# Performance work log

Hardware: AMD Instinct MI355X
Metric: run time of the kernel (lower is better)

The kernel has to match this reference:

```python
import math
import jax, jax.numpy as jnp
from jax import lax
import numpy as np

D_MODEL = 2048
BATCH = 2
SEQ = 16384
DEPTH = 2

S5_WIDTH = D_MODEL // 4
S5_GROUP = 16
S5_GROUPS = S5_WIDTH // S5_GROUP
S5_STATE = 64
HEAD_DIM = 64
ATTN_HEADS = 8
ATTN_KV_HEADS = 2
ATTN_WIDTH = ATTN_HEADS * HEAD_DIM
IDX_HEADS = 4
IDX_DIM = 64
TOPK_MAX = 256
Q_BLOCK = 128
SSD_WIDTH = D_MODEL // 2
SSD_HEAD_DIM = 64
SSD_HEADS = SSD_WIDTH // SSD_HEAD_DIM
SSD_GROUPS = 2
SSD_STATE = 128
SSD_CONV = 4
SSD_CHUNK = 128
SSD_XBC = SSD_WIDTH + 2 * SSD_GROUPS * SSD_STATE
MEM_LEN = 256
MEM_HEADS = 4
MEM_WIDTH = MEM_HEADS * HEAD_DIM
N_BRANCH = 4
ROPE_THETA = 500000.0
ROPE_DIM = HEAD_DIM // 4
DEEPNORM_ALPHA = (2 * DEPTH) ** 0.25
DEEPNORM_BETA = (8 * DEPTH) ** -0.25
LN_EPS = 1e-5
RMS_EPS = 1e-5

SPLITS = (
    ('s5_u', S5_WIDTH), ('s5_z', S5_WIDTH),
    ('att_q', ATTN_WIDTH), ('att_k', ATTN_KV_HEADS * HEAD_DIM), ('att_v', ATTN_KV_HEADS * HEAD_DIM), ('att_z', ATTN_WIDTH),
    ('idx_q', IDX_HEADS * IDX_DIM), ('idx_k', IDX_DIM), ('idx_w', IDX_HEADS),
    ('ssd_z', SSD_WIDTH), ('ssd_xbc', SSD_XBC), ('ssd_dt', SSD_HEADS),
    ('mem_q', MEM_WIDTH), ('mem_z', MEM_WIDTH),
    ('gates', N_BRANCH * D_MODEL),
)
IN_WIDTH = sum(w for _, w in SPLITS)


def split_columns(h):
    offs = np.cumsum([w for _, w in SPLITS])[:-1].tolist()
    return dict(zip([n for n, _ in SPLITS], jnp.split(h, offs, axis=-1)))


def layer_norm(x, g, b):
    xf = x.astype(jnp.float32)
    mu = jnp.mean(xf, -1, keepdims=True)
    var = jnp.mean(jnp.square(xf - mu), -1, keepdims=True)
    return ((xf - mu) * lax.rsqrt(var + LN_EPS) * g + b).astype(x.dtype)


def partial_rope(x, pos):
    half = ROPE_DIM // 2
    inv = ROPE_THETA ** (-jnp.arange(half, dtype=jnp.float32) * 2.0 / ROPE_DIM)
    ang = pos.astype(jnp.float32)[:, :, None, None] * inv
    cos, sin = jnp.cos(ang), jnp.sin(ang)
    xr = x[..., :ROPE_DIM].astype(jnp.float32)
    x1, x2 = xr[..., :half], xr[..., half:]
    rot = jnp.concatenate([x1 * cos - x2 * sin, x2 * cos + x1 * sin], -1).astype(x.dtype)
    return jnp.concatenate([rot, x[..., ROPE_DIM:]], -1)


def _complex_affine_combine(e1, e2):
    a1r, a1i, b1r, b1i = e1
    a2r, a2i, b2r, b2i = e2
    ar = a2r * a1r - a2i * a1i
    ai = a2r * a1i + a2i * a1r
    br = a2r * b1r - a2i * b1i + b2r
    bi = a2r * b1i + a2i * b1r + b2i
    return (ar, ai, br, bi)


def s5_mixer(u, lam_re, lam_im, log_dt, b_re, b_im, c_re, c_im, d_skip, w_glu, b_glu):
    bsz, L, _ = u.shape
    f32 = jnp.float32
    uf = u.reshape(bsz, L, S5_GROUPS, S5_GROUP).astype(f32)
    dt = jnp.exp(log_dt.astype(f32))[:, None]
    lr, li = lam_re.astype(f32), lam_im.astype(f32)
    mag = jnp.exp(lr * dt)
    ar, ai = mag * jnp.cos(li * dt), mag * jnp.sin(li * dt)
    den = lr * lr + li * li
    nr, ni = ar - 1.0, ai
    fr, fi = (nr * lr + ni * li) / den, (ni * lr - nr * li) / den
    bbr = fr[..., None] * b_re - fi[..., None] * b_im
    bbi = fr[..., None] * b_im + fi[..., None] * b_re
    bu_r = jnp.einsum('blgh,gph->blgp', uf, bbr.astype(f32))
    bu_i = jnp.einsum('blgh,gph->blgp', uf, bbi.astype(f32))
    a_r = jnp.broadcast_to(ar, bu_r.shape)
    a_i = jnp.broadcast_to(ai, bu_r.shape)
    _, _, s_r, s_i = lax.associative_scan(_complex_affine_combine, (a_r, a_i, bu_r, bu_i), axis=1)
    y = (jnp.einsum('blgp,ghp->blgh', s_r, c_re.astype(f32))
         - jnp.einsum('blgp,ghp->blgh', s_i, c_im.astype(f32))
         + d_skip.astype(f32) * uf)
    y = jax.nn.gelu(y.reshape(bsz, L, S5_WIDTH))
    y = y * jax.nn.sigmoid(y @ w_glu.astype(f32) + b_glu.astype(f32))
    return y.astype(u.dtype)


def dsa_attention(q, k, v, qi, ki, wi):
    bsz, L = q.shape[:2]
    f32 = jnp.float32
    topk = min(TOPK_MAX, L // 4)
    nb = L // Q_BLOCK
    grp = ATTN_HEADS // ATTN_KV_HEADS
    key_pos = jnp.arange(L)
    kif = ki.astype(f32)

    def blockify(t):
        return jnp.moveaxis(t.reshape((bsz, nb, Q_BLOCK) + t.shape[2:]), 1, 0)

    def block(args):
        qb, qib, wib, start = args
        qpos = start + jnp.arange(Q_BLOCK)
        visible = key_pos[None, :] <= qpos[:, None]
        s = jax.nn.relu(jnp.einsum('bqhd,bsd->bqhs', qib.astype(f32), kif))
        score = jnp.einsum('bqhs,bqh->bqs', s, wib.astype(f32))
        score = jnp.where(visible[None], score, -jnp.inf)
        _, sel = lax.top_k(score, topk)
        valid = sel <= qpos[None, :, None]
        kg = jax.vmap(lambda kk, ii: kk[ii])(k, sel)
        vg = jax.vmap(lambda vv, ii: vv[ii])(v, sel)
        qg = qb.reshape(bsz, Q_BLOCK, ATTN_KV_HEADS, grp, HEAD_DIM)
        logits = jnp.einsum('bqgjd,bqkgd->bqgjk', qg, kg).astype(f32) * (HEAD_DIM ** -0.5)
        logits = jnp.where(valid[:, :, None, None, :], logits, -jnp.inf)
        p = jax.nn.softmax(logits, axis=-1).astype(vg.dtype)
        o = jnp.einsum('bqgjk,bqkgd->bqgjd', p, vg)
        return o.reshape(bsz, Q_BLOCK, ATTN_WIDTH)

    starts = jnp.arange(nb) * Q_BLOCK
    out = lax.map(block, (blockify(q), blockify(qi), blockify(wi), starts))
    return jnp.moveaxis(out, 0, 1).reshape(bsz, L, ATTN_WIDTH)


def causal_depthwise_conv(x, w, b):
    y = lax.conv_general_dilated(x, w[:, None, :].astype(x.dtype), window_strides=(1,),
                                 padding=[(SSD_CONV - 1, 0)], dimension_numbers=('NWC', 'WIO', 'NWC'),
                                 feature_group_count=x.shape[-1])
    return y + b


def ssd_mixer(z, xbc, dt_raw, conv_w, conv_b, dt_bias, a_log, d_skip, norm_g):
    bsz, L, _ = xbc.shape
    f32 = jnp.float32
    hpg = SSD_HEADS // SSD_GROUPS
    nc = L // SSD_CHUNK
    xbc = jax.nn.silu(causal_depthwise_conv(xbc, conv_w, conv_b))
    xs, bm, cm = jnp.split(xbc, [SSD_WIDTH, SSD_WIDTH + SSD_GROUPS * SSD_STATE], axis=-1)
    x5 = xs.reshape(bsz, nc, SSD_CHUNK, SSD_GROUPS, hpg, SSD_HEAD_DIM).astype(f32)
    bm = bm.reshape(bsz, nc, SSD_CHUNK, SSD_GROUPS, SSD_STATE).astype(f32)
    cm = cm.reshape(bsz, nc, SSD_CHUNK, SSD_GROUPS, SSD_STATE).astype(f32)
    dt = jax.nn.softplus(dt_raw.astype(f32) + dt_bias.astype(f32))
    dt = dt.reshape(bsz, nc, SSD_CHUNK, SSD_GROUPS, hpg)
    a = -jnp.exp(a_log.astype(f32)).reshape(SSD_GROUPS, hpg)
    acs = jnp.cumsum(jnp.moveaxis(dt * a, 2, -1), axis=-1)
    xdt = x5 * dt[..., None]
    idx = jnp.arange(SSD_CHUNK)
    causal = idx[:, None] >= idx[None, :]
    seg = acs[..., :, None] - acs[..., None, :]
    lmat = jnp.exp(jnp.where(causal, seg, -jnp.inf))
    cb = jnp.einsum('bclgn,bcsgn->bcgls', cm, bm)
    y_diag = jnp.einsum('bcgls,bcgjls,bcsgjp->bclgjp', cb, lmat, xdt)
    decay_states = jnp.exp(acs[..., -1:] - acs)
    states = jnp.einsum('bclgn,bcgjl,bclgjp->bcgjpn', bm, decay_states, xdt)
    chunk_decay = jnp.exp(acs[..., -1])

    def step(h, inp):
        st, dec = inp
        return h * dec[..., None, None] + st, h

    h0 = jnp.zeros_like(states[:, 0])
    _, prev = lax.scan(step, h0, (jnp.moveaxis(states, 1, 0), jnp.moveaxis(chunk_decay, 1, 0)))
    prev = jnp.moveaxis(prev, 0, 1)
    y_off = jnp.einsum('bclgn,bcgjpn,bcgjl->bclgjp', cm, prev, jnp.exp(acs))
    y = y_diag + y_off + x5 * d_skip.astype(f32).reshape(SSD_GROUPS, hpg)[..., None]
    y = y.reshape(bsz, L, SSD_WIDTH) * jax.nn.silu(z.astype(f32))
    yg = y.reshape(bsz, L, SSD_GROUPS, SSD_WIDTH // SSD_GROUPS)
    yg = yg * lax.rsqrt(jnp.mean(yg * yg, -1, keepdims=True) + RMS_EPS)
    return (yg.reshape(bsz, L, SSD_WIDTH) * norm_g.astype(f32)).astype(z.dtype)


def memory_attention(q, k, v):
    logits = jnp.einsum('blhd,bmhd->bhlm', q, k).astype(jnp.float32) * (HEAD_DIM ** -0.5)
    p = jax.nn.softmax(logits, axis=-1).astype(v.dtype)
    return jnp.einsum('bhlm,bmhd->blhd', p, v)


def nrm(k, shape, scale):
    return jax.random.normal(k, shape, jnp.float32) * scale


def setup_inputs(seed: int = 0) -> dict:
    key = jax.random.key(seed)
    ks = list(jax.random.split(key, 32))
    nd = DEPTH
    G, P, H = S5_GROUPS, S5_STATE, S5_GROUP
    x = nrm(ks[0], (BATCH, SEQ, D_MODEL), 1.0)
    mem = nrm(ks[1], (BATCH, MEM_LEN, D_MODEL), 1.0)
    positions = (jax.random.randint(ks[2], (BATCH, 1), 0, 4096) + jnp.arange(SEQ)[None, :]).astype(jnp.int32)
    w_in = nrm(ks[3], (nd, D_MODEL, IN_WIDTH), D_MODEL ** -0.5)
    b_gate = nrm(ks[4], (nd, N_BRANCH * D_MODEL), 0.02)
    s5_lam_re = -0.5 + nrm(ks[5], (nd, G, P), 0.01)
    s5_lam_im = math.pi * jnp.arange(P, dtype=jnp.float32) + nrm(ks[6], (nd, G, P), 0.01)
    s5_log_dt = jax.random.uniform(ks[7], (nd, G), jnp.float32, math.log(1e-3), math.log(1e-1))
    s5_b_re = nrm(ks[8], (nd, G, P, H), (2 * H) ** -0.5)
    s5_b_im = nrm(ks[9], (nd, G, P, H), (2 * H) ** -0.5)
    s5_c_re = nrm(ks[10], (nd, G, H, P), (2 * P) ** -0.5)
    s5_c_im = nrm(ks[11], (nd, G, H, P), (2 * P) ** -0.5)
    s5_d = nrm(ks[12], (nd, G, H), 1.0)
    s5_w_glu = nrm(ks[13], (nd, S5_WIDTH, S5_WIDTH), S5_WIDTH ** -0.5)
    s5_b_glu = nrm(ks[14], (nd, S5_WIDTH), 0.02)
    ssd_conv_w = nrm(ks[15], (nd, SSD_CONV, SSD_XBC), SSD_CONV ** -0.5)
# ... rest of the reference not shown
```

## Files before the change

kernel.hip:

```cpp
#include <hip/hip_runtime.h>
#include <hip/hip_cooperative_groups.h>
#include <cstdio>
#include <cmath>
namespace cg = cooperative_groups;

#ifndef MK_COOP
#define MK_COOP 1
#endif
#ifndef PROBE_MASK
#define PROBE_MASK 0
#endif

typedef unsigned short bf;
typedef short bf16x8 __attribute__((ext_vector_type(8)));
typedef float f32x16 __attribute__((ext_vector_type(16)));
typedef float f32x4 __attribute__((ext_vector_type(4)));

#define TT 32768
#define LSEQ 16384
#define DM 2048
#define INW 13908
#define PW 5760
#define C_S5U 0
#define C_S5Z 512
#define C_ATQ 1024
#define C_ATK 1536
#define C_ATV 1664
#define C_ATZ 1792
#define C_IDQ 2304
#define C_IDK 2560
#define C_IDW 2624
#define C_SSZ 2640
#define C_XBC 3664
#define C_SDT 5200
#define C_MEQ 5216
#define C_MEZ 5472
#define YW 2304
#define Y_S5 0
#define Y_ATT 512
#define Y_SSD 1024
#define Y_MEM 2048
#define CAP 448

struct Params {
  const float *x, *mem; const int* pos;
  const float *w_in, *b_gate, *lam_re, *lam_im, *log_dt, *b_re, *b_im, *c_re, *c_im, *s5_d, *w_glu, *b_glu,
      *conv_w, *conv_b, *dt_bias, *a_log, *ssd_d, *norm_g, *mem_w_kv, *w_br_s5, *w_br_attn, *w_br_ssd, *w_br_mem,
      *w_out, *ln_g, *ln_b;
  float* out;
  bf *WinT, *WbrT, *WoutT, *WgluT, *WmemT, *memb, *xb, *P, *Y, *YG, *KIF, *MK, *MVT, *CM, *KVC, *GS;
  float *ST, *CS, *END, *CD, *SB, *SA;
  float inv[8];
};

__device__ __forceinline__ float ozero() { float z = 0.f; asm volatile("" : "+v"(z)); return z; }
__device__ __forceinline__ int otid_full() { int t = threadIdx.x; asm volatile("" : "+v"(t)); return t; }
__device__ __forceinline__ int otid() { return otid_full() & 255; }
#define HB (otid_full() >> 8)
#define VB ((int)blockIdx.x * 2 + HB)
#define G2 ((int)gridDim.x * 2)
__device__ __forceinline__ float bf2f(bf v) { return __uint_as_float(((unsigned)v) << 16); }
__device__ __forceinline__ float bflo(unsigned u) { return __uint_as_float(u << 16); }
__device__ __forceinline__ float bfhi(unsigned u) { return __uint_as_float(u & 0xFFFF0000u); }
__device__ __forceinline__ unsigned pk2(float lo, float hi) {
  unsigned r; asm("v_cvt_pk_bf16_f32 %0, %1, %2" : "=v"(r) : "v"(lo), "v"(hi)); return r;
}
__device__ __forceinline__ bf f2bf(float f) { return (bf)(pk2(f, 0.f) & 0xFFFFu); }
__device__ __forceinline__ float sigmoidf_(float x) { return 1.f / (1.f + __expf(-x)); }
__device__ __forceinline__ float siluf_(float x) { return x / (1.f + __expf(-x)); }
__device__ __forceinline__ float geluf_(float x) {
  float u = 0.7978845608028654f * (x + 0.044715f * x * x * x);
  float t = 1.f - 2.f / (1.f + __expf(2.f * u));
  return 0.5f * x * (1.f + t);
}
__device__ __forceinline__ f32x16 mfma32(bf16x8 a, bf16x8 b, f32x16 c) { return __builtin_amdgcn_mfma_f32_32x32x16_bf16(a, b, c, 0, 0, 0); }
__device__ __forceinline__ f32x4 mfma16(bf16x8 a, bf16x8 b, f32x4 c) { return __builtin_amdgcn_mfma_f32_16x16x32_bf16(a, b, c, 0, 0, 0); }

__device__ __forceinline__ bool tile_map(int L, int nMt, int nNt, int SM, int SN, int& tm, int& tn) {
  int per = SM * SN; int x = L & 7; int jj = L >> 3; int sl = jj / per; int j = jj - sl * per; int S = sl * 8 + x;
  int nSn = nNt / SN; int NS = (nMt / SM) * nSn;
  if (S >= NS) return false;
  int mg = S / nSn, ng = S - mg * nSn;
  tm = mg * SM + j / SN; tn = ng * SN + j % SN; return true;
}

typedef unsigned u32x4 __attribute__((ext_vector_type(4)));
struct GStage { u32x4 a0, a1, b0, b1; };
#define G_LOAD(S, ko) { S.a0 = *(const u32x4*)(ga + (ko)); S.a1 = *(const u32x4*)(ga + a64 + (ko)); S.b0 = *(const u32x4*)(gb + (ko)); S.b1 = *(const u32x4*)(gb + b64 + (ko)); }
#define G_WRITE(S, base) { *(u32x4*)(sA + (base) + woff) = S.a0; *(u32x4*)(sA + (base) + woff + 5120) = S.a1; *(u32x4*)(sB + (base) + woff) = S.b0; *(u32x4*)(sB + (base) + woff + 5120) = S.b1; }
#define G_ITER(kt, cur, S)                                                          \
  {                                                                                 \
    _Pragma("unroll") for (int ks = 0; ks < 2; ks++) {                              \
      bf16x8 a0 = *(const bf16x8*)(sA + (cur) + aoff + ks * 32);                    \
      bf16x8 a1 = *(const bf16x8*)(sA + (cur) + aoff + 2560 + ks * 32);             \
      bf16x8 b0 = *(const bf16x8*)(sB + (cur) + boff + ks * 32);                    \
      bf16x8 b1 = *(const bf16x8*)(sB + (cur) + boff + 2560 + ks * 32);             \
      acc[0][0] = mfma32(b0, a0, acc[0][0]);                                        \
      acc[0][1] = mfma32(b1, a0, acc[0][1]);                                        \
      acc[1][0] = mfma32(b0, a1, acc[1][0]);                                        \
      acc[1][1] = mfma32(b1, a1, acc[1][1]);                                        \
    }                                                                               \
    if ((kt) + 1 < nk) {                                                            \
      G_WRITE(S, 10240 - (cur))                                                     \
      if ((kt) + 1 + D < nk) G_LOAD(S, ((kt) + 1 + D) * 32)                         \
    }                                                                               \
    __syncthreads();                                                                \
  }
template <int D>
__device__ __forceinline__ void gemm_acc(const bf* __restrict__ A, int lda, const bf* __restrict__ Bt, int ldb, int K,
                                         f32x16 (&acc)[2][2], char* sm) {
  const int tid = otid(), lane = tid & 63, w = tid >> 6, wr = w >> 1, wc = w & 1, r32 = lane & 31, h5 = lane >> 5;
// ... 95 lines not shown
  { const char* a1 = cA + (size_t)(nt - 1) * kstep;
    G8_LDB(B0, 0, 0); G8_LDA(At, 0, 0); G8_STAGE(G8_OSA(1, 1), a1 + hstepA, voffA);
    G8_BAR; G8_WAIT_L(0); G8_MMA(0, 0, At, B0); G8_BAR;
    G8_LDB(B1, 0, 1); G8_BAR; G8_WAIT_L(0); G8_MMA(0, 1, At, B1); G8_BAR;
    G8_LDA(At, 0, 1); G8_WAIT_V(4); G8_BAR; G8_WAIT_L(0); G8_MMA(1, 0, At, B0); G8_MMA(1, 1, At, B1); G8_BAR; }
  { G8_LDB(B0, 1, 0); G8_LDA(At, 1, 0); G8_WAIT_V(2); G8_BAR; G8_WAIT_L(0); G8_MMA(0, 0, At, B0); G8_BAR;
    G8_LDB(B1, 1, 1); G8_WAIT_V(0); G8_BAR; G8_WAIT_L(0); G8_MMA(0, 1, At, B1); G8_BAR;
    G8_LDA(At, 1, 1); G8_BAR; G8_WAIT_L(0); G8_MMA(1, 0, At, B0); G8_MMA(1, 1, At, B1); G8_BAR; }
  if (wr == 0) G8_BAR;
}
#define ZERO_ACC8(a) { float z_ = 0.f; asm volatile("" : "+v"(z_)); _Pragma("unroll") for (int i_ = 0; i_ < 2; i_++) _Pragma("unroll") for (int j_ = 0; j_ < 2; j_++) _Pragma("unroll") for (int m_ = 0; m_ < 4; m_++) _Pragma("unroll") for (int n_ = 0; n_ < 2; n_++) a[i_][j_][m_][n_] = (f32x4){z_, z_, z_, z_}; }
__device__ __forceinline__ bool tile_order(int L, int nM, int nN, int& pm, int& pn) {
  const int nwg = nM * nN; if (L >= nwg) return false;
  int wgid = L; { const int q = nwg / 8, r = nwg % 8, xcd = wgid % 8, off = wgid / 8; wgid = (xcd < r ? xcd * (q + 1) : r * (q + 1) + (xcd - r) * q) + off; }
  const int nig = 8 * nN, gid = wgid / nig, fm = gid * 8, gsz = (nM - fm) < 8 ? (nM - fm) : 8;
  pm = fm + ((wgid % nig) % gsz); pn = (wgid % nig) / gsz; return true;
}

__device__ __forceinline__ void transpose_tile(const float* __restrict__ src, int R, int C, bf* __restrict__ dst, int ldd, int off, int tile, bf* sm) {
  const int tilesC = (C + 63) >> 6;
  const int tr = tile / tilesC, tc = tile - tr * tilesC;
  const int r0 = tr * 64, c0 = tc * 64;
  const int tid = otid();
#pragma unroll
  for (int i = 0; i < 4; i++) {
    int r = (tid >> 4) + 16 * i; int c = (tid & 15) * 4;
    const float zt_ = ozero(); float4 v = make_float4(zt_, zt_, zt_, zt_);
    if (c0 + c < C) v = *(const float4*)(src + (size_t)(r0 + r) * C + c0 + c);
    sm[(c + 0) * 66 + r] = f2bf(v.x); sm[(c + 1) * 66 + r] = f2bf(v.y);
    sm[(c + 2) * 66 + r] = f2bf(v.z); sm[(c + 3) * 66 + r] = f2bf(v.w);
  }
  __syncthreads();
  {
    int c = tid >> 2, ch = (tid & 3) * 16;
    if (c0 + c < C) {
      unsigned wv[8];
#pragma unroll
      for (int k = 0; k < 8; k++) wv[k] = *(const unsigned*)(sm + c * 66 + ch + 2 * k);
      bf* d = dst + (size_t)(c0 + c) * ldd + off + r0 + ch;
      *(uint4*)d = make_uint4(wv[0], wv[1], wv[2], wv[3]);
      *(uint4*)(d + 8) = make_uint4(wv[4], wv[5], wv[6], wv[7]);
    }
  }
  __syncthreads();
}

__device__ __forceinline__ bool try_tr(int& t, const float* src, int R, int C, bf* dst, int ldd, int off, bf* sm) {
  int nt = (R >> 6) * ((C + 63) >> 6);
  if (t < nt) { transpose_tile(src, R, C, dst, ldd, off, t, sm); return true; }
  t -= nt; return false;
}

__device__ __forceinline__ void phase0(const Params& p, char* smc) {
  bf* sm = (bf*)(smc + HB * 65536);
  const int perLayer = 32 * 218 + 256 + 256 + 512 + 128 + 1024 + 64 + 256;
  for (int task = VB; task < 2 * perLayer; task += G2) {
    int layer = task / perLayer; int t = task - layer * perLayer;
    bf* WbrL = p.WbrT + (size_t)layer * 2048 * YW;
    if (try_tr(t, p.w_in + (size_t)layer * DM * INW, 2048, INW, p.WinT + (size_t)layer * INW * 2048, 2048, 0, sm)) continue;
    if (try_tr(t, p.w_br_s5 + (size_t)layer * 512 * 2048, 512, 2048, WbrL, YW, 0, sm)) continue;
    if (try_tr(t, p.w_br_attn + (size_t)layer * 512 * 2048, 512, 2048, WbrL, YW, 512, sm)) continue;
    if (try_tr(t, p.w_br_ssd + (size_t)layer * 1024 * 2048, 1024, 2048, WbrL, YW, 1024, sm)) continue;
    if (try_tr(t, p.w_br_mem + (size_t)layer * 256 * 2048, 256, 2048, WbrL, YW, 2048, sm)) continue;
    if (try_tr(t, p.w_out + (size_t)layer * 2048 * 2048, 2048, 2048, p.WoutT + (size_t)layer * 2048 * 2048, 2048, 0, sm)) continue;
    if (try_tr(t, p.w_glu + (size_t)layer * 512 * 512, 512, 512, p.WgluT + (size_t)layer * 512 * 512, 512, 0, sm)) continue;
    if (try_tr(t, p.mem_w_kv + (size_t)layer * 2048 * 512, 2048, 512, p.WmemT + (size_t)layer * 512 * 2048, 2048, 0, sm)) continue;
  }
  const size_t gtid = (size_t)blockIdx.x * 512 + otid_full(), gstr = (size_t)gridDim.x * 512;
  for (size_t i = gtid; i < (size_t)TT * DM / 8; i += gstr) {
    float4 a = *(const float4*)(p.x + i * 8), b = *(const float4*)(p.x + i * 8 + 4);
    *(uint4*)(p.xb + i * 8) = make_uint4(pk2(a.x, a.y), pk2(a.z, a.w), pk2(b.x, b.y), pk2(b.z, b.w));
  }
  for (size_t i = gtid; i < (size_t)512 * DM / 8; i += gstr) {
    float4 a = *(const float4*)(p.mem + i * 8), b = *(const float4*)(p.mem + i * 8 + 4);
    *(uint4*)(p.memb + i * 8) = make_uint4(pk2(a.x, a.y), pk2(a.z, a.w), pk2(b.x, b.y), pk2(b.z, b.w));
  }
  for (size_t i = gtid; i < (size_t)TT; i += gstr) {
    const float ps = (float)p.pos[i];
#pragma unroll
    for (int j = 0; j < 8; j++) {
      float ang = ps * p.inv[j];
      float s, c; sincosf(ang, &s, &c);
      p.CS[i * 16 + j] = c; p.CS[i * 16 + 8 + j] = s;
    }
  }
  for (size_t i = gtid; i < 2 * 32 * 64; i += gstr) {
    int pp = (int)(i & 63), g = (int)((i >> 6) & 31), layer = (int)(i >> 11);
    float dt = expf(p.log_dt[layer * 32 + g]);
    float lr = p.lam_re[i], li = p.lam_im[i];
    float mag = expf(lr * dt);
    float sn, cs; sincosf(li * dt, &sn, &cs);
    float ar = mag * cs, ai = mag * sn;
    float den = lr * lr + li * li;
    float nr = ar - 1.f, ni = ai;
    float fr = (nr * lr + ni * li) / den, fi = (ni * lr - nr * li) / den;
    float* sb = p.SB + i * 32;
    const float* bre = p.b_re + i * 16; const float* bim = p.b_im + i * 16;
    for (int h = 0; h < 16; h++) {
      float br = bre[h], bi = bim[h];
      sb[h] = fr * br - fi * bi; sb[16 + h] = fr * bi + fi * br;
    }
    float pr = ar, pi = ai;
    for (int k = 0; k < 7; k++) { float nr2 = pr * pr - pi * pi, ni2 = 2.f * pr * pi; pr = nr2; pi = ni2; }
    p.SA[i * 4 + 0] = ar; p.SA[i * 4 + 1] = ai; p.SA[i * 4 + 2] = pr; p.SA[i * 4 + 3] = pi;
    for (int h = 0; h < 16; h++) {
      size_t ci = ((size_t)(layer * 32 + g) * 16 + h);
      p.CM[ci * 128 + pp] = f2bf(p.c_re[ci * 64 + pp]);
// ... 490 lines not shown
    const float z_ = ozero(); f32x4 acc = {z_, z_, z_, z_};
    acc = mfma16(a0, qf[0], acc); acc = mfma16(a1, qf[1], acc);
    st[kb] = acc * 0.125f;
  }
  float mx = -3.0e38f;
#pragma unroll
  for (int kb = 0; kb < 16; kb++)
#pragma unroll
    for (int r = 0; r < 4; r++) mx = fmaxf(mx, st[kb][r]);
  mx = fmaxf(mx, __shfl_xor(mx, 16)); mx = fmaxf(mx, __shfl_xor(mx, 32));
  float sum = 0.f;
#pragma unroll
  for (int kb = 0; kb < 16; kb++)
#pragma unroll
    for (int r = 0; r < 4; r++) { float e = __expf(st[kb][r] - mx); st[kb][r] = e; sum += e; }
  sum += __shfl_xor(sum, 16); sum += __shfl_xor(sum, 32);
  const float rinv = 1.f / sum;
  f32x4 o[4];
#pragma unroll
  for (int mb = 0; mb < 4; mb++) { const float z_ = ozero(); o[mb] = (f32x4){z_, z_, z_, z_}; }
#pragma unroll
  for (int k2 = 0; k2 < 8; k2++) {
    bf16x8 pf;
    unsigned q0 = pk2(st[2 * k2][0], st[2 * k2][1]), q1 = pk2(st[2 * k2][2], st[2 * k2][3]);
    unsigned q2 = pk2(st[2 * k2 + 1][0], st[2 * k2 + 1][1]), q3 = pk2(st[2 * k2 + 1][2], st[2 * k2 + 1][3]);
    pf[0] = (short)(q0 & 0xFFFF); pf[1] = (short)(q0 >> 16); pf[2] = (short)(q1 & 0xFFFF); pf[3] = (short)(q1 >> 16);
    pf[4] = (short)(q2 & 0xFFFF); pf[5] = (short)(q2 >> 16); pf[6] = (short)(q3 & 0xFFFF); pf[7] = (short)(q3 >> 16);
#pragma unroll
    for (int mb = 0; mb < 4; mb++) {
      const bf* vp = mvt + (size_t)(16 * mb + n16) * 256 + 32 * k2 + 4 * kq;
      uint2 v0 = *(const uint2*)vp, v1 = *(const uint2*)(vp + 16);
      bf16x8 af;
      af[0] = (short)(v0.x & 0xFFFF); af[1] = (short)(v0.x >> 16); af[2] = (short)(v0.y & 0xFFFF); af[3] = (short)(v0.y >> 16);
      af[4] = (short)(v1.x & 0xFFFF); af[5] = (short)(v1.x >> 16); af[6] = (short)(v1.y & 0xFFFF); af[7] = (short)(v1.y >> 16);
      o[mb] = mfma16(af, pf, o[mb]);
    }
  }
  const size_t tok = tok0 + n16;
#pragma unroll
  for (int mb = 0; mb < 4; mb++) {
    const int d = 16 * mb + 4 * kq;
    uint2 zz = *(const uint2*)(p.P + tok * PW + C_MEZ + h * 64 + d);
    float v0 = o[mb][0] * rinv * siluf_(bflo(zz.x)), v1 = o[mb][1] * rinv * siluf_(bfhi(zz.x));
    float v2 = o[mb][2] * rinv * siluf_(bflo(zz.y)), v3 = o[mb][3] * rinv * siluf_(bfhi(zz.y));
    *(uint2*)(p.Y + tok * YW + Y_MEM + h * 64 + d) = make_uint2(pk2(v0, v1), pk2(v2, v3));
  }
}

__device__ __forceinline__ void dsa_wave(const Params& p, int rank, char* sm) {
  const int tid = otid(), lane = tid & 63, w = tid >> 6, r32 = lane & 31, h5 = lane >> 5;
  const int b = rank & 1, qg = 2047 - (rank >> 1), l0 = qg * 8;
  const size_t tokb = (size_t)b * LSEQ;
  unsigned* cand = (unsigned*)(sm + w * (8 * CAP * 4));
  bf* Pb = (bf*)(sm + 4 * 8 * CAP * 4 + w * 2048);
  bf16x8 aq[4];
  {
    const bf* qp = p.P + (tokb + l0 + (r32 >> 2)) * PW + C_IDQ + (r32 & 3) * 64 + 8 * h5;
#pragma unroll
    for (int ks = 0; ks < 4; ks++) aq[ks] = *(const bf16x8*)(qp + ks * 16);
  }
  float wv[4][4]; int ql[4];
#pragma unroll
  for (int g = 0; g < 4; g++) {
    ql[g] = l0 + 2 * g + h5;
    uint2 u = *(const uint2*)(p.P + (tokb + ql[g]) * PW + C_IDW);
    wv[g][0] = bflo(u.x) * 0.0625f; wv[g][1] = bfhi(u.x) * 0.0625f; wv[g][2] = bflo(u.y) * 0.0625f; wv[g][3] = bfhi(u.y) * 0.0625f;
  }
  unsigned Tg[4] = {0u, 0u, 0u, 0u};
  unsigned Tq = 0u; int cntv = 0;
  const int ntile = (l0 + 7) / 32 + 1;
  const bf* kif = p.KIF + (size_t)b * 512 * 2048 + lane * 8;
  bf16x8 bk[4];
#pragma unroll
  for (int ks = 0; ks < 4; ks++) bk[ks] = *(const bf16x8*)(kif + ks * 512);
  const unsigned ltmask = (1u << r32) - 1u;
  for (int tile = 0; tile < ntile; tile++) {
    bf16x8 bc[4];
#pragma unroll
    for (int ks = 0; ks < 4; ks++) bc[ks] = bk[ks];
    if (tile + 1 < ntile) {
#pragma unroll
      for (int ks = 0; ks < 4; ks++) bk[ks] = *(const bf16x8*)(kif + (size_t)(tile + 1) * 2048 + ks * 512);
    }
    unsigned long long over = __ballot(lane < 8 && cntv > CAP - 32);
    if (over) {
      while (over) {
        const int q = __builtin_ctzll(over); over &= over - 1;
        const int n = __builtin_amdgcn_readlane(cntv, q);
        unsigned* cb_ = cand + q * CAP;
        unsigned e[7];
#pragma unroll
        for (int i = 0; i < 7; i++) e[i] = (i * 64 + lane < n) ? cb_[i * 64 + lane] : 0u;
        unsigned T = 0u;
        for (int bit = 31; bit >= 0; bit--) {
          const unsigned cnd = T | (1u << bit); int cc = 0;
#pragma unroll
          for (int i = 0; i < 7; i++) cc += __popcll(__ballot(e[i] >= cnd));
          if (cc >= 256) T = cnd;
        }
        int pos = 0;
#pragma unroll
        for (int i = 0; i < 7; i++) {
          const bool keep = e[i] >= T; const unsigned long long m = __ballot(keep);
          if (keep) cb_[pos + __popcll(m & ((1ull << lane) - 1ull))] = e[i];
          pos += __popcll(m);
        }
        if (lane == q) { cntv = pos; Tq = T; }
      }
#pragma unroll
      for (int g = 0; g < 4; g++) {
        unsigned tlo = __builtin_amdgcn_readlane(Tq, 2 * g), thi = __builtin_amdgcn_readlane(Tq, 2 * g + 1);
        Tg[g] = h5 ? thi : tlo;
      }
    }
    f32x16 acc;
    { const float z_ = ozero();
#pragma unroll
    for (int r = 0; r < 16; r++) acc[r] = z_; }
#pragma unroll
    for (int ks = 0; ks < 4; ks++) acc = mfma32(aq[ks], bc[ks], acc);
    const int kidx = tile * 32 + r32;
#pragma unroll
    for (int g = 0; g < 4; g++) {
      float sc = fmaxf(acc[4 * g], 0.f) * wv[g][0] + fmaxf(acc[4 * g + 1], 0.f) * wv[g][1] +
                 fmaxf(acc[4 * g + 2], 0.f) * wv[g][2] + fmaxf(acc[4 * g + 3], 0.f) * wv[g][3];
      sc += 0.f;
      unsigned u = __float_as_uint(sc); u ^= (u >> 31) ? 0xFFFFFFFFu : 0x80000000u;
      const unsigned pk = (u & 0xFFFFC000u) | (unsigned)(16383 - kidx);
      const bool pass = (kidx <= ql[g]) && (pk > Tg[g]);
      const unsigned long long m = __ballot(pass);
      if (m) {
        const unsigned lo = (unsigned)m, hi = (unsigned)(m >> 32);
        const int cA = __builtin_amdgcn_readlane(cntv, 2 * g), cB = __builtin_amdgcn_readlane(cntv, 2 * g + 1);
        if (pass) {
          const int base = h5 ? cB : cA; const unsigned mm = h5 ? hi : lo;
          cand[(2 * g + h5) * CAP + base + __popc(mm & ltmask)] = pk;
        }
        if (lane == 2 * g) cntv += __popc(lo);
        if (lane == 2 * g + 1) cntv += __popc(hi);
      }
    }
  }
  {
    unsigned long long over = __ballot(lane < 8 && cntv > 256);
    while (over) {
      const int q = __builtin_ctzll(over); over &= over - 1;
      const int n = __builtin_amdgcn_readlane(cntv, q);
      unsigned* cb_ = cand + q * CAP;
      unsigned e[7];
#pragma unroll
      for (int i = 0; i < 7; i++) e[i] = (i * 64 + lane < n) ? cb_[i * 64 + lane] : 0u;
      unsigned T = 0u;
      for (int bit = 31; bit >= 0; bit--) {
        const unsigned cnd = T | (1u << bit); int cc = 0;
#pragma unroll
        for (int i = 0; i < 7; i++) cc += __popcll(__ballot(e[i] >= cnd));
        if (cc >= 256) T = cnd;
      }
      int pos = 0;
#pragma unroll
      for (int i = 0; i < 7; i++) {
        const bool keep = e[i] >= T; const unsigned long long m = __ballot(keep);
        if (keep) cb_[pos + __popcll(m & ((1ull << lane) - 1ull))] = e[i];
        pos += __popcll(m);
      }
      if (lane == q) { cntv = pos; Tq = T; }
    }
  }
  __builtin_amdgcn_wave_barrier();
  const int n16 = lane & 15, kq = lane >> 4;
  for (int q = 0; q < 8; q++) {
    const int n = __builtin_amdgcn_readlane(cntv, q);
    const unsigned* sel = cand + q * CAP;
    const size_t tq = tokb + l0 + q;
    for (int grp = 0; grp < 2; grp++) {
      bf16x8 qa0, qa1;
#pragma unroll
      for (int k = 0; k < 8; k++) { int zi_ = 0; asm volatile("" : "+v"(zi_)); qa0[k] = (short)zi_; qa1[k] = (short)zi_; }
      if (n16 < 4) {
        const bf* qp = p.P + tq * PW + C_ATQ + (grp * 4 + n16) * 64 + 8 * kq;
        qa0 = *(const bf16x8*)qp; qa1 = *(const bf16x8*)(qp + 32);
      }
      f32x4 lg[16];
#pragma unroll
      for (int t = 0; t < 16; t++) {
        const int slot = t * 16 + n16; const bool valid = slot < n;
        const int key = valid ? (16383 - (int)(sel[slot] & 0x3FFFu)) : 0;
        const bf* kp = p.P + (tokb + key) * PW + C_ATK + grp * 64 + 8 * kq;
        bf16x8 b0 = *(const bf16x8*)kp, b1 = *(const bf16x8*)(kp + 32);
        const float zc_ = ozero(); f32x4 cc = {zc_, zc_, zc_, zc_};
        cc = mfma16(qa0, b0, cc); cc = mfma16(qa1, b1, cc);
        const bool ok = valid && (kq == 0);
#pragma unroll
        for (int r = 0; r < 4; r++) lg[t][r] = ok ? cc[r] * 0.125f : -3.0e38f;
      }
      float mx[4], sm4[4];
#pragma unroll
      for (int r = 0; r < 4; r++) {
        float m = lg[0][r];
#pragma unroll
        for (int t = 1; t < 16; t++) m = fmaxf(m, lg[t][r]);
#pragma unroll
        for (int off = 1; off < 64; off <<= 1) m = fmaxf(m, __shfl_xor(m, off));
        mx[r] = m;
      }
#pragma unroll
      for (int r = 0; r < 4; r++) {
        float s = 0.f;
#pragma unroll
        for (int t = 0; t < 16; t++) { float e = (lg[t][r] > -1.0e38f) ? __expf(lg[t][r] - mx[r]) : 0.f; lg[t][r] = e; s += e; }
#pragma unroll
        for (int off = 1; off < 64; off <<= 1) s += __shfl_xor(s, off);
        sm4[r] = s;
      }
      __builtin_amdgcn_wave_barrier();
      if (kq == 0) {
#pragma unroll
        for (int t = 0; t < 16; t++)
          *(uint2*)(Pb + (t * 16 + n16) * 4) = make_uint2(pk2(lg[t][0], lg[t][1]), pk2(lg[t][2], lg[t][3]));
      }
      __builtin_amdgcn_wave_barrier();
      float o[32];
#pragma unroll
      for (int i = 0; i < 32; i++) o[i] = ozero();
      const int ksg = lane >> 3, dc = lane & 7;
#pragma unroll 4
      for (int stp = 0; stp < 32; stp++) {
        const int slot = stp * 8 + ksg;
        const int key = (slot < n) ? (16383 - (int)(sel[slot] & 0x3FFFu)) : 0;
        uint2 pp = *(const uint2*)(Pb + slot * 4);
        uint4 vv = *(const uint4*)(p.P + (tokb + key) * PW + C_ATV + grp * 64 + dc * 8);
        float ph[4] = {bflo(pp.x), bfhi(pp.x), bflo(pp.y), bfhi(pp.y)};
        float vf[8] = {bflo(vv.x), bfhi(vv.x), bflo(vv.y), bfhi(vv.y), bflo(vv.z), bfhi(vv.z), bflo(vv.w), bfhi(vv.w)};
#pragma unroll
        for (int hh = 0; hh < 4; hh++)
#pragma unroll
          for (int d = 0; d < 8; d++) o[hh * 8 + d] += ph[hh] * vf[d];
      }
      const bool b5 = (lane >> 5) & 1, b4 = (lane >> 4) & 1, b3 = (lane >> 3) & 1;
      float o16[16], o8[8], o4[4];
#pragma unroll
      for (int i = 0; i < 16; i++) { float lo = o[i], hi = o[16 + i]; float snd = b5 ? lo : hi; float kp = b5 ? hi : lo; o16[i] = kp + __shfl_xor(snd, 32); }
#pragma unroll
      for (int i = 0; i < 8; i++) { float lo = o16[i], hi = o16[8 + i]; float snd = b4 ? lo : hi; float kp = b4 ? hi : lo; o8[i] = kp + __shfl_xor(snd, 16); }
#pragma unroll
      for (int i = 0; i < 4; i++) { float lo = o8[i], hi = o8[4 + i]; float snd = b3 ? lo : hi; float kp = b3 ? hi : lo; o4[i] = kp + __shfl_xor(snd, 8); }
      const int hsel = (b5 ? 2 : 0) + (b4 ? 1 : 0);
      const float ssum = b5 ? (b4 ? sm4[3] : sm4[2]) : (b4 ? sm4[1] : sm4[0]);
      const float rinv = 1.f / ssum;
      const int col = (grp * 4 + hsel) * 64 + dc * 8 + (b3 ? 4 : 0);
      uint2 zz = *(const uint2*)(p.P + tq * PW + C_ATZ + col);
      float v0 = o4[0] * rinv * siluf_(bflo(zz.x)), v1 = o4[1] * rinv * siluf_(bfhi(zz.x));
      float v2 = o4[2] * rinv * siluf_(bflo(zz.y)), v3 = o4[3] * rinv * siluf_(bfhi(zz.y));
      *(uint2*)(p.Y + tq * YW + Y_ATT + col) = make_uint2(pk2(v0, v1), pk2(v2, v3));
    }
  }
}

__device__ __forceinline__ void phaseB(const Params& p, int layer, char* sm0) {
  const int total = 512 + 2048 + 2048;
  char* sm = sm0 + HB * 65536;
  for (int t = VB; t < total; t += G2) {
    if (t < 512) ssd_pass1(p, layer, t, sm);
    else if (t < 2560) s5_pass1(p, layer, t - 512, sm);
    else mem_attn(p, layer, t - 2560);
  }
}
__device__ __forceinline__ void phaseC(const Params& p, int layer, char* sm0, bool dsa_only) {
  const int G = G2;
  const int total = dsa_only ? 1024 : 1024 + 256 + 16;
  char* sm = sm0 + HB * 65536;
  for (int i = VB; i < total; i += G) {
    if (i < 1024) {
      int rr = i / G, pos = i - rr * G; int idx = i;
      if ((rr & 1) && (rr * G + G <= 1024)) idx = rr * G + (G - 1 - pos);
      __syncthreads();
      dsa_wave(p, idx * 4 + (otid() >> 6), sm);
    } else if (i < 1280) ssd_statepass(p, i - 1024);
    else s5_carry(p, layer, i - 1280);
  }
}
__device__ __forceinline__ void phaseD(const Params& p, int layer, char* sm0) {
  const int total = 256 + 1024;
  char* sm = sm0 + HB * 65536;
  for (int t = VB; t < total; t += G2) {
    if (t < 256) s5_pass2(p, layer, t, sm);
    else ssd_pass2(p, layer, t - 256, sm);
  }
}

__device__ __forceinline__ void phaseE(const Params& p, int layer) {
  const int tidf = otid_full();
  const int wid = __builtin_amdgcn_readfirstlane(tidf >> 6), lane = tidf & 63, wr = wid >> 2, wc = wid & 3, fr = lane & 15, fq = lane >> 4;
  const bf* Wl = p.WinT + (size_t)layer * INW * 2048;
  const bf* Wb = p.WbrT + (size_t)layer * 2048 * YW;
  bf* merged = p.P;
  char* gsb = (char*)p.GS + (size_t)blockIdx.x * 131072;
  const unsigned gs_lane0 = (unsigned)tidf * 16u, lane_c40 = (unsigned)fq * 16u, lane_m0 = (unsigned)(fr * 2048 + fq * 4) * 2u;
  for (int L = blockIdx.x; L < 1024; L += gridDim.x) {
    int pm, pn; tile_order(L, 128, 8, pm, pn);
    const int brow = pm * 256, bcol = pn * 256;
#pragma unroll 1
    for (int s = 0; s < 8; s++) {
      const int br = s >> 1; const bool isBr = (s & 1) != 0;
      const int koff = br == 0 ? 0 : (br == 1 ? 512 : (br == 2 ? 1024 : 2048));
      const int kb = br == 2 ? 1024 : (br == 3 ? 256 : 512);
      const bf* A_ = isBr ? p.Y + koff : p.xb; const int lda_ = isBr ? YW : 2048;
      const bf* B_ = isBr ? Wb + koff : Wl + (size_t)(5716 + br * 2048) * 2048; const int ldb_ = isBr ? YW : 2048;
      const int K_ = isBr ? kb : 2048;
      f32x4 acc[2][2][4][2]; ZERO_ACC8(acc);
      gemm256(A_, lda_, B_, ldb_, K_, brow, bcol, acc);
      unsigned gs_lane = gs_lane0, lane_c4 = lane_c40, lane_m = lane_m0;
      asm volatile("" : "+v"(gs_lane), "+v"(lane_c4), "+v"(lane_m));
      if (!isBr) {
        const char* bgb = (const char*)(p.b_gate + (size_t)layer * 8192 + br * 2048 + bcol + wc * 32);
#pragma unroll
        for (int ai = 0; ai < 2; ai++)
#pragma unroll
          for (int bj = 0; bj < 2; bj++)
#pragma unroll
            for (int m = 0; m < 4; m++) {
              unsigned q[4];
#pragma unroll
              for (int n = 0; n < 2; n++) {
                float4 bg = *(const float4*)(bgb + (bj * 128 + n * 16) * 4 + lane_c4);
                f32x4 v = acc[ai][bj][m][n];
                q[2 * n] = pk2(sigmoidf_(v[0] + bg.x), sigmoidf_(v[1] + bg.y));
                q[2 * n + 1] = pk2(sigmoidf_(v[2] + bg.z), sigmoidf_(v[3] + bg.w));
              }
              *(uint4*)(gsb + ((ai * 2 + bj) * 4 + m) * 8192 + gs_lane) = make_uint4(q[0], q[1], q[2], q[3]);
              __builtin_amdgcn_sched_barrier(0);
            }
      } else {
        char* mb = (char*)merged + ((size_t)(brow + wr * 64) * 2048 + bcol + wc * 32) * 2;
#pragma unroll
        for (int ai = 0; ai < 2; ai++)
#pragma unroll
// ... 100 lines not shown
    grid.sync();
#pragma unroll 1
    for (int r = 0; r < nD; r++) phaseD(p, layer, sm);
    grid.sync();
#pragma unroll 1
    for (int r = 0; r < nE; r++) phaseE(p, layer);
    grid.sync();
    phaseF(p, layer); grid.sync();
    phaseG(p, layer);
    if (layer == 0) grid.sync();
  }
}

extern "C" void kernel_launch(void* const* d_in, const int* in_sizes, int n_in, void* d_out, int out_size, void* d_ws,
                              size_t ws_size, hipStream_t stream) {
  Params p{};
  p.x = (const float*)d_in[0]; p.mem = (const float*)d_in[1]; p.pos = (const int*)d_in[2];
  p.w_in = (const float*)d_in[3]; p.b_gate = (const float*)d_in[4]; p.lam_re = (const float*)d_in[5];
  p.lam_im = (const float*)d_in[6]; p.log_dt = (const float*)d_in[7]; p.b_re = (const float*)d_in[8];
  p.b_im = (const float*)d_in[9]; p.c_re = (const float*)d_in[10]; p.c_im = (const float*)d_in[11];
  p.s5_d = (const float*)d_in[12]; p.w_glu = (const float*)d_in[13]; p.b_glu = (const float*)d_in[14];
  p.conv_w = (const float*)d_in[15]; p.conv_b = (const float*)d_in[16]; p.dt_bias = (const float*)d_in[17];
  p.a_log = (const float*)d_in[18]; p.ssd_d = (const float*)d_in[19]; p.norm_g = (const float*)d_in[20];
  p.mem_w_kv = (const float*)d_in[21]; p.w_br_s5 = (const float*)d_in[22]; p.w_br_attn = (const float*)d_in[23];
  p.w_br_ssd = (const float*)d_in[24]; p.w_br_mem = (const float*)d_in[25]; p.w_out = (const float*)d_in[26];
  p.ln_g = (const float*)d_in[27]; p.ln_b = (const float*)d_in[28];
  p.out = (float*)d_out;
  char* ws = (char*)d_ws; size_t off = 0;
  auto carve = [&](size_t bytes) { char* r = ws + off; off += (bytes + 255) & ~(size_t)255; return r; };
  p.WinT = (bf*)carve((size_t)2 * INW * 2048 * 2);
  p.WbrT = (bf*)carve((size_t)2 * 2048 * YW * 2);
  p.WoutT = (bf*)carve((size_t)2 * 2048 * 2048 * 2);
  p.WgluT = (bf*)carve((size_t)2 * 512 * 512 * 2);
  p.WmemT = (bf*)carve((size_t)2 * 512 * 2048 * 2);
  p.memb = (bf*)carve((size_t)512 * 2048 * 2);
  p.xb = (bf*)carve((size_t)TT * 2048 * 2);
  p.P = (bf*)carve((size_t)TT * PW * 2);
  p.Y = (bf*)carve((size_t)TT * YW * 2);
  p.YG = (bf*)carve((size_t)TT * 512 * 2);
  p.KIF = (bf*)carve((size_t)TT * 64 * 2);
  p.MK = (bf*)carve((size_t)2 * 2 * 4 * 256 * 64 * 2);
  p.MVT = (bf*)carve((size_t)2 * 2 * 4 * 256 * 64 * 2);
  p.CM = (bf*)carve((size_t)2 * 32 * 16 * 128 * 2);
  p.ST = (float*)carve((size_t)2 * 128 * 131072 * 4);
  p.CS = (float*)carve((size_t)TT * 16 * 4);
  p.END = (float*)carve((size_t)2 * 128 * 32 * 64 * 2 * 4);
  p.CD = (float*)carve((size_t)2 * 128 * 16 * 4);
  p.SB = (float*)carve((size_t)2 * 32 * 64 * 32 * 4);
  p.SA = (float*)carve((size_t)2 * 32 * 64 * 4 * 4);
  p.KVC = (bf*)carve((size_t)TT * 256 * 2);
  p.GS = (bf*)carve((size_t)256 * 16 * 512 * 16);
  if (off > ws_size) { fprintf(stderr, "workspace too small: need %zu have %zu\n", off, ws_size); return; }
  for (int j = 0; j < 8; j++) p.inv[j] = (float)pow(500000.0, -(double)j / 8.0);
  const size_t kDynLds = 131072;
  static int grid_blocks = 0;
  if (!grid_blocks) {
    int dev = 0, cus = 0, per_cu = 0;
    (void)hipGetDevice(&dev);
    (void)hipDeviceGetAttribute(&cus, hipDeviceAttributeMultiprocessorCount, dev);
    (void)hipFuncSetAttribute((const void*)mega_kernel, hipFuncAttributeMaxDynamicSharedMemorySize, (int)kDynLds);
    (void)hipOccupancyMaxActiveBlocksPerMultiprocessor(&per_cu, mega_kernel, 512, kDynLds);
    if (per_cu > 1) per_cu = 1;
    grid_blocks = cus * per_cu;
    if (grid_blocks > 256) grid_blocks = 256;
    grid_blocks -= grid_blocks % 8;
  }
  void* args[] = {&p};
  hipError_t e = hipLaunchCooperativeKernel((void*)mega_kernel, dim3(grid_blocks), dim3(512), args, kDynLds, stream);
  if (e != hipSuccess) fprintf(stderr, "cooperative launch failed: %s (grid %d)\n", hipGetErrorString(e), grid_blocks);
}
```

Measured before the change: 11.54 ms.

## Rework DSA top-k candidate filter with float prefilter, deeper prefetch, larger buffers

Reworks the DSA indexer top-k scan: candidate buffers grow to 512 entries per query, enlarging the per-half LDS region, and K-index tiles are prefetched four deep instead of one. A float threshold test skips the packing work on tiles with no passing score. Compaction is checked every second tile, and its bitwise threshold search stops after 18 bits when few candidates remain. Sparse attention now gathers K/V from the compact KVC buffer instead of the wide P rows. It also adds a probe-controlled repeat loop and uses more registers, which may reduce occupancy.

```diff
diff --git a/kernel.hip b/kernel.hip
--- a/kernel.hip
+++ b/kernel.hip
@@ -40,7 +40,8 @@
 #define Y_ATT 512
 #define Y_SSD 1024
 #define Y_MEM 2048
-#define CAP 448
+#define CAP 512
+#define HALF_LDS 73728
 
 struct Params {
   const float *x, *mem; const int* pos;
@@ -56,7 +57,7 @@
 __device__ __forceinline__ float ozero() { float z = 0.f; asm volatile("" : "+v"(z)); return z; }
 __device__ __forceinline__ int otid_full() { int t = threadIdx.x; asm volatile("" : "+v"(t)); return t; }
 __device__ __forceinline__ int otid() { return otid_full() & 255; }
-#define HB (otid_full() >> 8)
+#define HB (__builtin_amdgcn_readfirstlane(otid_full() >> 8))
 #define VB ((int)blockIdx.x * 2 + HB)
 #define G2 ((int)gridDim.x * 2)
 __device__ __forceinline__ float bf2f(bf v) { return __uint_as_float(((unsigned)v) << 16); }
@@ -258,7 +259,7 @@
 }
 
 __device__ __forceinline__ void phase0(const Params& p, char* smc) {
-  bf* sm = (bf*)(smc + HB * 65536);
+  bf* sm = (bf*)(smc + HB * HALF_LDS);
   const int perLayer = 32 * 218 + 256 + 256 + 512 + 128 + 1024 + 64 + 256;
   for (int task = VB; task < 2 * perLayer; task += G2) {
     int layer = task / perLayer; int t = task - layer * perLayer;
@@ -855,7 +856,7 @@
   const int b = rank & 1, qg = 2047 - (rank >> 1), l0 = qg * 8;
   const size_t tokb = (size_t)b * LSEQ;
   unsigned* cand = (unsigned*)(sm + w * (8 * CAP * 4));
-  bf* Pb = (bf*)(sm + 4 * 8 * CAP * 4 + w * 2048);
+  bf* Pb = (bf*)(sm + 65536 + w * 2048);
   bf16x8 aq[4];
   {
     const bf* qp = p.P + (tokb + l0 + (r32 >> 2)) * PW + C_IDQ + (r32 & 3) * 64 + 8 * h5;
@@ -869,78 +870,105 @@
     uint2 u = *(const uint2*)(p.P + (tokb + ql[g]) * PW + C_IDW);
     wv[g][0] = bflo(u.x) * 0.0625f; wv[g][1] = bfhi(u.x) * 0.0625f; wv[g][2] = bflo(u.y) * 0.0625f; wv[g][3] = bfhi(u.y) * 0.0625f;
   }
-  unsigned Tg[4] = {0u, 0u, 0u, 0u};
+  unsigned Tg[4] = {0u, 0u, 0u, 0u}; float Tf[4];
   unsigned Tq = 0u; int cntv = 0;
+  int nrep_ = (PROBE_MASK & 32) ? 2 : 1; asm volatile("" : "+s"(nrep_));
+#pragma unroll 1
+  for (int rep_ = 0; rep_ < nrep_; rep_++) {
+  Tg[0] = Tg[1] = Tg[2] = Tg[3] = 0u; Tq = 0u; cntv = 0;
+  Tf[0] = Tf[1] = Tf[2] = Tf[3] = -__builtin_inff();
   const int ntile = (l0 + 7) / 32 + 1;
   const bf* kif = p.KIF + (size_t)b * 512 * 2048 + lane * 8;
-  bf16x8 bk[4];
-#pragma unroll
-  for (int ks = 0; ks < 4; ks++) bk[ks] = *(const bf16x8*)(kif + ks * 512);
+  bf16x8 bq[4][4];
+#pragma unroll
+  for (int s = 0; s < 4; s++)
+    if (s < ntile) {
+#pragma unroll
+      for (int ks = 0; ks < 4; ks++) bq[s][ks] = *(const bf16x8*)(kif + (size_t)s * 2048 + ks * 512);
+    }
   const unsigned ltmask = (1u << r32) - 1u;
-  for (int tile = 0; tile < ntile; tile++) {
-    bf16x8 bc[4];
-#pragma unroll
-    for (int ks = 0; ks < 4; ks++) bc[ks] = bk[ks];
-    if (tile + 1 < ntile) {
-#pragma unroll
-      for (int ks = 0; ks < 4; ks++) bk[ks] = *(const bf16x8*)(kif + (size_t)(tile + 1) * 2048 + ks * 512);
-    }
-    unsigned long long over = __ballot(lane < 8 && cntv > CAP - 32);
-    if (over) {
-      while (over) {
-        const int q = __builtin_ctzll(over); over &= over - 1;
-        const int n = __builtin_amdgcn_readlane(cntv, q);
-        unsigned* cb_ = cand + q * CAP;
-        unsigned e[7];
-#pragma unroll
-        for (int i = 0; i < 7; i++) e[i] = (i * 64 + lane < n) ? cb_[i * 64 + lane] : 0u;
-        unsigned T = 0u;
-        for (int bit = 31; bit >= 0; bit--) {
-          const unsigned cnd = T | (1u << bit); int cc = 0;
-#pragma unroll
-          for (int i = 0; i < 7; i++) cc += __popcll(__ballot(e[i] >= cnd));
-          if (cc >= 256) T = cnd;
+  for (int tile0 = 0; tile0 < ntile; tile0 += 4) {
+#pragma unroll
+    for (int u = 0; u < 4; u++) {
+      if ((u & 1) == 0) {
+        unsigned long long over = __ballot(lane < 8 && cntv > CAP - 64);
+        if (over) {
+          while (over) {
+            const int q = __builtin_ctzll(over); over &= over - 1;
+            const int n = __builtin_amdgcn_readlane(cntv, q);
+            unsigned* cb_ = cand + q * CAP;
+            unsigned e[8];
+#pragma unroll
+            for (int i = 0; i < 8; i++) e[i] = (i * 64 + lane < n) ? cb_[i * 64 + lane] : 0u;
+            unsigned T = 0u; int cT = n;
+            for (int bit = 31; bit >= 14; bit--) {
+              const unsigned cnd = T | (1u << bit); int cc = 0;
+#pragma unroll
+              for (int i = 0; i < 8; i++) cc += __popcll(__ballot(e[i] >= cnd));
+              if (cc >= 256) { T = cnd; cT = cc; }
+            }
+            if (cT > 320) {
+              for (int bit = 13; bit >= 0; bit--) {
+                const unsigned cnd = T | (1u << bit); int cc = 0;
+#pragma unroll
+                for (int i = 0; i < 8; i++) cc += __popcll(__ballot(e[i] >= cnd));
+                if (cc >= 256) T = cnd;
+              }
+            }
+            int pos = 0;
+#pragma unroll
+            for (int i = 0; i < 8; i++) {
+              const bool keep = e[i] >= T; const unsigned long long m = __ballot(keep);
+              if (keep) cb_[pos + __popcll(m & ((1ull << lane) - 1ull))] = e[i];
+              pos += __popcll(m);
+            }
+            if (lane == q) { cntv = pos; Tq = T; }
+          }
+#pragma unroll
+          for (int g = 0; g < 4; g++) {
+            unsigned tlo = __builtin_amdgcn_readlane(Tq, 2 * g), thi = __builtin_amdgcn_readlane(Tq, 2 * g + 1);
+            Tg[g] = h5 ? thi : tlo;
+            const unsigned sh = Tg[g] & 0xFFFFC000u;
+            const unsigned fb = (sh & 0x80000000u) ? (sh ^ 0x80000000u) : ~sh;
+            Tf[g] = Tg[g] ? __uint_as_float(fb) : -__builtin_inff();
+          }
         }
-        int pos = 0;
-#pragma unroll
-        for (int i = 0; i < 7; i++) {
-          const bool keep = e[i] >= T; const unsigned long long m = __ballot(keep);
-          if (keep) cb_[pos + __popcll(m & ((1ull << lane) - 1ull))] = e[i];
-          pos += __popcll(m);
+      }
+      const int tile = tile0 + u;
+      if (tile >= ntile) break;
+      f32x16 acc = {0.f, 0.f, 0.f, 0.f, 0.f, 0.f, 0.f, 0.f, 0.f, 0.f, 0.f, 0.f, 0.f, 0.f, 0.f, 0.f};
+#pragma unroll
+      for (int ks = 0; ks < 4; ks++) acc = mfma32(aq[ks], bq[u][ks], acc);
+      if (tile + 4 < ntile) {
+#pragma unroll
+        for (int ks = 0; ks < 4; ks++) bq[u][ks] = *(const bf16x8*)(kif + (size_t)(tile + 4) * 2048 + ks * 512);
+      }
+      const int kidx = tile * 32 + r32;
+      const bool diag = (tile * 32 + 31 > l0);
+#pragma unroll
+      for (int g = 0; g < 4; g++) {
+        const float r0 = __int_as_float(max(__float_as_int(acc[4 * g]), 0)), r1 = __int_as_float(max(__float_as_int(acc[4 * g + 1]), 0));
+        const float r2 = __int_as_float(max(__float_as_int(acc[4 * g + 2]), 0)), r3 = __int_as_float(max(__float_as_int(acc[4 * g + 3]), 0));
+        float sc = r0 * wv[g][0]; sc = fmaf(r1, wv[g][1], sc); sc = fmaf(r2, wv[g][2], sc); sc = fmaf(r3, wv[g][3], sc);
+        bool c = sc >= Tf[g];
+        if (diag) c = c && (kidx <= ql[g]);
+        if (__ballot(c)) {
+          const float s2 = sc + 0.f;
+          unsigned uu = __float_as_uint(s2); uu ^= ((unsigned)((int)uu >> 31) | 0x80000000u);
+          const unsigned pk = (uu & 0xFFFFC000u) | (unsigned)(16383 - kidx);
+          const bool pass = c && (pk >= Tg[g]);
+          const unsigned long long m = __ballot(pass);
+          if (m) {
+            const unsigned lo = (unsigned)m, hi = (unsigned)(m >> 32);
+            const int cA = __builtin_amdgcn_readlane(cntv, 2 * g), cB = __builtin_amdgcn_readlane(cntv, 2 * g + 1);
+            if (pass) {
+              const int base = h5 ? cB : cA; const unsigned mm = h5 ? hi : lo;
+              cand[(2 * g + h5) * CAP + base + __popc(mm & ltmask)] = pk;
+            }
+            if (lane == 2 * g) cntv += __popc(lo);
+            if (lane == 2 * g + 1) cntv += __popc(hi);
+          }
         }
-        if (lane == q) { cntv = pos; Tq = T; }
-      }
-#pragma unroll
-      for (int g = 0; g < 4; g++) {
-        unsigned tlo = __builtin_amdgcn_readlane(Tq, 2 * g), thi = __builtin_amdgcn_readlane(Tq, 2 * g + 1);
-        Tg[g] = h5 ? thi : tlo;
-      }
-    }
-    f32x16 acc;
-    { const float z_ = ozero();
-#pragma unroll
-    for (int r = 0; r < 16; r++) acc[r] = z_; }
-#pragma unroll
-    for (int ks = 0; ks < 4; ks++) acc = mfma32(aq[ks], bc[ks], acc);
-    const int kidx = tile * 32 + r32;
-#pragma unroll
-    for (int g = 0; g < 4; g++) {
-      float sc = fmaxf(acc[4 * g], 0.f) * wv[g][0] + fmaxf(acc[4 * g + 1], 0.f) * wv[g][1] +
-                 fmaxf(acc[4 * g + 2], 0.f) * wv[g][2] + fmaxf(acc[4 * g + 3], 0.f) * wv[g][3];
-      sc += 0.f;
-      unsigned u = __float_as_uint(sc); u ^= (u >> 31) ? 0xFFFFFFFFu : 0x80000000u;
-      const unsigned pk = (u & 0xFFFFC000u) | (unsigned)(16383 - kidx);
-      const bool pass = (kidx <= ql[g]) && (pk > Tg[g]);
-      const unsigned long long m = __ballot(pass);
-      if (m) {
-        const unsigned lo = (unsigned)m, hi = (unsigned)(m >> 32);
-        const int cA = __builtin_amdgcn_readlane(cntv, 2 * g), cB = __builtin_amdgcn_readlane(cntv, 2 * g + 1);
-        if (pass) {
-          const int base = h5 ? cB : cA; const unsigned mm = h5 ? hi : lo;
-          cand[(2 * g + h5) * CAP + base + __popc(mm & ltmask)] = pk;
-        }
-        if (lane == 2 * g) cntv += __popc(lo);
-        if (lane == 2 * g + 1) cntv += __popc(hi);
       }
     }
   }
@@ -950,25 +978,26 @@
       const int q = __builtin_ctzll(over); over &= over - 1;
       const int n = __builtin_amdgcn_readlane(cntv, q);
       unsigned* cb_ = cand + q * CAP;
-      unsigned e[7];
-#pragma unroll
-      for (int i = 0; i < 7; i++) e[i] = (i * 64 + lane < n) ? cb_[i * 64 + lane] : 0u;
+      unsigned e[8];
+#pragma unroll
+      for (int i = 0; i < 8; i++) e[i] = (i * 64 + lane < n) ? cb_[i * 64 + lane] : 0u;
       unsigned T = 0u;
       for (int bit = 31; bit >= 0; bit--) {
         const unsigned cnd = T | (1u << bit); int cc = 0;
 #pragma unroll
-        for (int i = 0; i < 7; i++) cc += __popcll(__ballot(e[i] >= cnd));
+        for (int i = 0; i < 8; i++) cc += __popcll(__ballot(e[i] >= cnd));
         if (cc >= 256) T = cnd;
       }
       int pos = 0;
 #pragma unroll
-      for (int i = 0; i < 7; i++) {
+      for (int i = 0; i < 8; i++) {
         const bool keep = e[i] >= T; const unsigned long long m = __ballot(keep);
         if (keep) cb_[pos + __popcll(m & ((1ull << lane) - 1ull))] = e[i];
         pos += __popcll(m);
       }
       if (lane == q) { cntv = pos; Tq = T; }
     }
+  }
   }
   __builtin_amdgcn_wave_barrier();
   const int n16 = lane & 15, kq = lane >> 4;
@@ -989,7 +1018,7 @@
       for (int t = 0; t < 16; t++) {
         const int slot = t * 16 + n16; const bool valid = slot < n;
         const int key = valid ? (16383 - (int)(sel[slot] & 0x3FFFu)) : 0;
-        const bf* kp = p.P + (tokb + key) * PW + C_ATK + grp * 64 + 8 * kq;
+        const bf* kp = p.KVC + (tokb + key) * 256 + grp * 64 + 8 * kq;
         bf16x8 b0 = *(const bf16x8*)kp, b1 = *(const bf16x8*)(kp + 32);
         const float zc_ = ozero(); f32x4 cc = {zc_, zc_, zc_, zc_};
         cc = mfma16(qa0, b0, cc); cc = mfma16(qa1, b1, cc);
@@ -1027,12 +1056,12 @@
 #pragma unroll
       for (int i = 0; i < 32; i++) o[i] = ozero();
       const int ksg = lane >> 3, dc = lane & 7;
-#pragma unroll 4
+#pragma unroll 8
       for (int stp = 0; stp < 32; stp++) {
         const int slot = stp * 8 + ksg;
         const int key = (slot < n) ? (16383 - (int)(sel[slot] & 0x3FFFu)) : 0;
         uint2 pp = *(const uint2*)(Pb + slot * 4);
-        uint4 vv = *(const uint4*)(p.P + (tokb + key) * PW + C_ATV + grp * 64 + dc * 8);
+        uint4 vv = *(const uint4*)(p.KVC + (tokb + key) * 256 + 128 + grp * 64 + dc * 8);
         float ph[4] = {bflo(pp.x), bfhi(pp.x), bflo(pp.y), bfhi(pp.y)};
         float vf[8] = {bflo(vv.x), bfhi(vv.x), bflo(vv.y), bfhi(vv.y), bflo(vv.z), bfhi(vv.z), bflo(vv.w), bfhi(vv.w)};
 #pragma unroll
@@ -1062,7 +1091,7 @@
 
 __device__ __forceinline__ void phaseB(const Params& p, int layer, char* sm0) {
   const int total = 512 + 2048 + 2048;
-  char* sm = sm0 + HB * 65536;
+  char* sm = sm0 + HB * HALF_LDS;
   for (int t = VB; t < total; t += G2) {
     if (t < 512) ssd_pass1(p, layer, t, sm);
     else if (t < 2560) s5_pass1(p, layer, t - 512, sm);
@@ -1072,10 +1101,11 @@
 __device__ __forceinline__ void phaseC(const Params& p, int layer, char* sm0, bool dsa_only) {
   const int G = G2;
   const int total = dsa_only ? 1024 : 1024 + 256 + 16;
-  char* sm = sm0 + HB * 65536;
-  for (int i = VB; i < total; i += G) {
+  char* sm = sm0 + HB * HALF_LDS;
+  int rr = 0;
+  for (int i = VB; i < total; i += G, rr++) {
     if (i < 1024) {
-      int rr = i / G, pos = i - rr * G; int idx = i;
+      int pos = i - rr * G; int idx = i;
       if ((rr & 1) && (rr * G + G <= 1024)) idx = rr * G + (G - 1 - pos);
       __syncthreads();
       dsa_wave(p, idx * 4 + (otid() >> 6), sm);
@@ -1085,7 +1115,7 @@
 }
 __device__ __forceinline__ void phaseD(const Params& p, int layer, char* sm0) {
   const int total = 256 + 1024;
-  char* sm = sm0 + HB * 65536;
+  char* sm = sm0 + HB * HALF_LDS;
   for (int t = VB; t < total; t += G2) {
     if (t < 256) s5_pass2(p, layer, t, sm);
     else ssd_pass2(p, layer, t - 256, sm);
@@ -1292,7 +1322,7 @@
   p.GS = (bf*)carve((size_t)256 * 16 * 512 * 16);
   if (off > ws_size) { fprintf(stderr, "workspace too small: need %zu have %zu\n", off, ws_size); return; }
   for (int j = 0; j < 8; j++) p.inv[j] = (float)pow(500000.0, -(double)j / 8.0);
-  const size_t kDynLds = 131072;
+  const size_t kDynLds = 2 * HALF_LDS;
   static int grid_blocks = 0;
   if (!grid_blocks) {
     int dev = 0, cus = 0, per_cu = 0;
```

New measurement: 10.99 ms. 4.8% less time.
